# Kernel optimization log

Hardware: AMD Instinct MI355X
Metric: run time of the kernel (lower is better)

The kernel has to match this reference:

```python
"""Hybrid decoder trunk: DEPTH layers of a Griffin-style parallel-branch block.

Each layer:
  h  = RMSNorm_pre(x)
  one combined input projection of h, its columns partitioned into
    [DeltaNet q | k | v | output gate z | beta | decay | SWA q | k | v | merge gate A | merge gate B]
  branch A: gated DeltaNet (causal short conv on q/k/v, per-head decay, chunked delta rule, gated RMSNorm)
  branch B: sliding-window GQA (window 128) with partial rotary and learned per-head sinks, banded blocks
  each branch is up-projected to D_MODEL, merged as sigmoid(gA)*yA + sigmoid(gB)*yB, then one output projection
  x += RMSNorm_post(mix)
  x += RMSNorm_post(W2 relu(W1 RMSNorm_pre(x))^2)
Inputs: x (BATCH, SEQ, D_MODEL) float32, positions (BATCH, SEQ) int32, per-layer weights stacked on a leading DEPTH axis.
Output: (BATCH, SEQ, D_MODEL).
"""
import jax, jax.numpy as jnp
from jax import lax
import numpy as np

D_MODEL = 1024
BATCH = 2
SEQ = 8192
DEPTH = 4

DN_HEADS = 8
DN_DK = 128
DN_DV = 128
DN_CONV = 4
DN_CHUNK = 64
SW_Q_HEADS = 16
SW_KV_HEADS = 2
SW_HEAD_DIM = 64
SW_WINDOW = 128
SW_BLOCK = 128
ROPE_THETA = 500000.0
ROT_DIM = SW_HEAD_DIM // 4
D_FF = 4 * D_MODEL
EPS = 1e-6

DN_QK_W = DN_HEADS * DN_DK
DN_V_W = DN_HEADS * DN_DV
SW_Q_W = SW_Q_HEADS * SW_HEAD_DIM
SW_KV_W = SW_KV_HEADS * SW_HEAD_DIM
IN_SPLITS = [DN_QK_W, DN_QK_W, DN_V_W, DN_V_W, DN_HEADS, DN_HEADS,
             SW_Q_W, SW_KV_W, SW_KV_W, D_MODEL, D_MODEL]
D_IN = sum(IN_SPLITS)
IN_OFFSETS = np.cumsum(IN_SPLITS)[:-1].tolist()


def rmsnorm(x, g):
    xf = x.astype(jnp.float32)
    y = xf * lax.rsqrt(jnp.mean(xf * xf, axis=-1, keepdims=True) + EPS)
    return (y * g.astype(jnp.float32)).astype(x.dtype)


def l2norm(t):
    tf = t.astype(jnp.float32)
    return tf * lax.rsqrt(jnp.sum(tf * tf, axis=-1, keepdims=True) + EPS)


def causal_conv_silu(x, w):
    S = x.shape[1]
    K = w.shape[0]
    xp = jnp.pad(x, ((0, 0), (K - 1, 0), (0, 0)))
    y = sum(xp[:, j:j + S] * w[j] for j in range(K))
    return jax.nn.silu(y)


def gated_delta_rule(q, k, v, g, beta):
    '''Chunked gated delta rule.
    S_t = exp(g_t) S_{t-1} (I - beta_t k_t k_t^T) + beta_t v_t k_t^T ; o_t = S_t q_t
    q,k (B,S,H,dk) f32, v (B,S,H,dv) f32, g,beta (B,S,H) f32 -> (B,S,H,dv) f32'''
    B, S, H, dk = q.shape
    dv = v.shape[-1]
    C = DN_CHUNK
    N = S // C

    def chunks(t):
        return t.reshape(B, N, C, H, -1).transpose(0, 3, 1, 2, 4)

    q, k, v = chunks(q), chunks(k), chunks(v)
    g = g.reshape(B, N, C, H).transpose(0, 3, 1, 2)
    beta = beta.reshape(B, N, C, H).transpose(0, 3, 1, 2)
    g = jnp.cumsum(g, axis=-1)

    idx = jnp.arange(C)
    causal = idx[:, None] >= idx[None, :]
    strict = idx[:, None] > idx[None, :]
    diff = g[..., :, None] - g[..., None, :]
    decay = jnp.where(causal, jnp.exp(jnp.where(causal, diff, 0.0)), 0.0)

    kb = k * beta[..., None]
    L = jnp.where(strict, jnp.einsum('bhnid,bhnjd->bhnij', kb, k) * decay, 0.0)
    u = lax.linalg.triangular_solve(L, v * beta[..., None], left_side=True,
                                    lower=True, unit_diagonal=True)
    w = lax.linalg.triangular_solve(L, kb * jnp.exp(g)[..., None], left_side=True,
                                    lower=True, unit_diagonal=True)
    a_intra = jnp.einsum('bhnid,bhnjd->bhnij', q, k) * decay
    q_dec = q * jnp.exp(g)[..., None]
    g_last = g[..., -1]
    k_dec = k * jnp.exp(g_last[..., None] - g)[..., None]

    def to_front(t):
        return jnp.moveaxis(t, 2, 0)

    xs = (to_front(q_dec), to_front(k_dec), to_front(u), to_front(w),
          to_front(a_intra), jnp.moveaxis(g_last, 2, 0))

    def step(state, inp):
        qd, kd, u_c, w_c, a_c, gl = inp
        v_new = u_c - jnp.einsum('bhcd,bhde->bhce', w_c, state)
        o = (jnp.einsum('bhcd,bhde->bhce', qd, state)
             + jnp.einsum('bhij,bhje->bhie', a_c, v_new))
        state = state * jnp.exp(gl)[..., None, None] + jnp.einsum('bhcd,bhce->bhde', kd, v_new)
        return state, o

    state0 = jnp.zeros((B, H, dk, dv), jnp.float32)
    _, o = lax.scan(step, state0, xs)
    return o.transpose(1, 0, 3, 2, 4).reshape(B, S, H, dv)


def deltanet_branch(q_in, k_in, v_in, z, b_in, a_in, conv_w, a_log, dt_bias, norm_g):
    B, S, _ = q_in.shape
    qkv = causal_conv_silu(jnp.concatenate([q_in, k_in, v_in], axis=-1), conv_w)
    q, k, v = jnp.split(qkv, [DN_QK_W, 2 * DN_QK_W], axis=-1)
    q = l2norm(q.reshape(B, S, DN_HEADS, DN_DK)) * (DN_DK ** -0.5)
    k = l2norm(k.reshape(B, S, DN_HEADS, DN_DK))
    v = v.reshape(B, S, DN_HEADS, DN_DV).astype(jnp.float32)
    beta = jax.nn.sigmoid(b_in.astype(jnp.float32))
    g = -jnp.exp(a_log.astype(jnp.float32)) * jax.nn.softplus(
        a_in.astype(jnp.float32) + dt_bias.astype(jnp.float32))
    o = gated_delta_rule(q, k, v, g, beta)
    o = rmsnorm(o, norm_g) * jax.nn.silu(z.reshape(B, S, DN_HEADS, DN_DV).astype(jnp.float32))
    return o.reshape(B, S, DN_V_W).astype(q_in.dtype)


def partial_rope(x, positions):
    half = ROT_DIM // 2
    inv_freq = ROPE_THETA ** (-jnp.arange(half, dtype=jnp.float32) * (2.0 / ROT_DIM))
    ang = positions.astype(jnp.float32)[..., None] * inv_freq
    cos = jnp.cos(ang)[:, :, None, :]
    sin = jnp.sin(ang)[:, :, None, :]
    xr = x[..., :ROT_DIM].astype(jnp.float32)
    x1, x2 = xr[..., :half], xr[..., half:]
    rot = jnp.concatenate([x1 * cos - x2 * sin, x2 * cos + x1 * sin], axis=-1)
    return jnp.concatenate([rot.astype(x.dtype), x[..., ROT_DIM:]], axis=-1)


def swa_sink_branch(q_in, k_in, v_in, positions, sinks):
    B, S, _ = q_in.shape
    G = SW_Q_HEADS // SW_KV_HEADS
    nb = S // SW_BLOCK
    q = partial_rope(q_in.reshape(B, S, SW_Q_HEADS, SW_HEAD_DIM), positions)
    k = partial_rope(k_in.reshape(B, S, SW_KV_HEADS, SW_HEAD_DIM), positions)
    v = v_in.reshape(B, S, SW_KV_HEADS, SW_HEAD_DIM)

    qb = q.reshape(B, nb, SW_BLOCK, SW_KV_HEADS, G, SW_HEAD_DIM).astype(jnp.float32)

    def band(t):
        tp = jnp.pad(t, ((0, 0), (SW_BLOCK, 0), (0, 0), (0, 0)))
        tb = tp.reshape(B, nb + 1, SW_BLOCK, SW_KV_HEADS, SW_HEAD_DIM)
        return jnp.concatenate([tb[:, :-1], tb[:, 1:]], axis=2)

    kw = band(k).astype(jnp.float32)
    vw = band(v)
    scores = jnp.einsum('bnqhgd,bnkhd->bnhgqk', qb, kw) * (SW_HEAD_DIM ** -0.5)

    qi = jnp.arange(SW_BLOCK)[:, None] + SW_BLOCK
    ki = jnp.arange(2 * SW_BLOCK)[None, :]
    off = qi - ki
    in_band = (off >= 0) & (off < SW_WINDOW)
    blk = jnp.arange(nb)[:, None, None]
    valid = (blk * SW_BLOCK + ki[None] - SW_BLOCK) >= 0
    mask = (in_band[None] & valid)[None, :, None, None]
    scores = jnp.where(mask, scores, -jnp.inf)

    sink = sinks.astype(jnp.float32).reshape(SW_KV_HEADS, G)[None, None, :, :, None, None]
    m = jnp.maximum(jnp.max(scores, axis=-1, keepdims=True), sink)
    p = jnp.exp(scores - m)
    probs = p / (jnp.sum(p, axis=-1, keepdims=True) + jnp.exp(sink - m))
    o = jnp.einsum('bnhgqk,bnkhd->bnqhgd', probs.astype(vw.dtype), vw)
    return o.reshape(B, S, SW_Q_W)


def hybrid_layer(x, positions, pre_mix_g, w_in, dn_conv_w, dn_a_log, dn_dt_bias, dn_norm_g,
                 sw_sinks, w_up_dn, w_up_sw, w_o, post_mix_g, pre_mlp_g, w_ff1, w_ff2,
                 post_mlp_g):
    h = rmsnorm(x, pre_mix_g)
    proj = h @ w_in
    (dn_q, dn_k, dn_v, dn_z, dn_b, dn_a, sw_q, sw_k, sw_v,
     gate_a, gate_b) = jnp.split(proj, IN_OFFSETS, axis=-1)
    y_a = deltanet_branch(dn_q, dn_k, dn_v, dn_z, dn_b, dn_a, dn_conv_w, dn_a_log,
                          dn_dt_bias, dn_norm_g) @ w_up_dn
    y_b = swa_sink_branch(sw_q, sw_k, sw_v, positions, sw_sinks) @ w_up_sw
    mix = (jax.nn.sigmoid(gate_a) * y_a + jax.nn.sigmoid(gate_b) * y_b) @ w_o
    x = x + rmsnorm(mix, post_mix_g)

    h2 = rmsnorm(x, pre_mlp_g)
    ff = jnp.square(jax.nn.relu(h2 @ w_ff1)) @ w_ff2
    return x + rmsnorm(ff, post_mlp_g)


def setup_inputs(seed: int = 0) -> dict:
    key = jax.random.key(seed)
    ks = jax.random.split(key, 20)
    f32 = jnp.float32

    def nrm(k, shape, scale):
        return jax.random.normal(k, shape, f32) * scale

    def gain(k, shape):
        return 1.0 + 0.02 * jax.random.normal(k, shape, f32)

    x = jax.random.normal(ks[0], (BATCH, SEQ, D_MODEL), f32)
    positions = jnp.broadcast_to(jnp.arange(SEQ, dtype=jnp.int32), (BATCH, SEQ))
    dt = jnp.exp(jax.random.uniform(ks[5], (DEPTH, DN_HEADS), f32,
                                    np.log(1e-3), np.log(1e-1)))
    return {
        'x': x,
        'positions': positions,
        'pre_mix_g': gain(ks[1], (DEPTH, D_MODEL)),
        'w_in': nrm(ks[2], (DEPTH, D_MODEL, D_IN), D_MODEL ** -0.5),
        'dn_conv_w': nrm(ks[3], (DEPTH, DN_CONV, 2 * DN_QK_W + DN_V_W), DN_CONV ** -0.5),
        'dn_a_log': jnp.log(jax.random.uniform(ks[4], (DEPTH, DN_HEADS), f32, 1.0, 16.0)),
        'dn_dt_bias': dt + jnp.log(-jnp.expm1(-dt)),
        'dn_norm_g': gain(ks[6], (DEPTH, DN_DV)),
        'sw_sinks': nrm(ks[7], (DEPTH, SW_Q_HEADS), 0.5),
        'w_up_dn': nrm(ks[8], (DEPTH, DN_V_W, D_MODEL), DN_V_W ** -0.5),
        'w_up_sw': nrm(ks[9], (DEPTH, SW_Q_W, D_MODEL), SW_Q_W ** -0.5),
        'w_o': nrm(ks[10], (DEPTH, D_MODEL, D_MODEL), D_MODEL ** -0.5),
        'post_mix_g': gain(ks[11], (DEPTH, D_MODEL)),
        'pre_mlp_g': gain(ks[12], (DEPTH, D_MODEL)),
        'w_ff1': nrm(ks[13], (DEPTH, D_MODEL, D_FF), D_MODEL ** -0.5),
        'w_ff2': nrm(ks[14], (DEPTH, D_FF, D_MODEL), D_FF ** -0.5),
        'post_mlp_g': gain(ks[15], (DEPTH, D_MODEL)),
    }


def reference(x, positions, pre_mix_g, w_in, dn_conv_w, dn_a_log, dn_dt_bias, dn_norm_g,
              sw_sinks, w_up_dn, w_up_sw, w_o, post_mix_g, pre_mlp_g, w_ff1, w_ff2,
              post_mlp_g):
    for l in range(DEPTH):
        x = hybrid_layer(x, positions, pre_mix_g[l], w_in[l], dn_conv_w[l], dn_a_log[l],
                         dn_dt_bias[l], dn_norm_g[l], sw_sinks[l], w_up_dn[l], w_up_sw[l],
                         w_o[l], post_mix_g[l], pre_mlp_g[l], w_ff1[l], w_ff2[l],
                         post_mlp_g[l])
    return x
```

## Files before the change

### kernel.hip

```cpp
#include <hip/hip_runtime.h>
#include <hip/hip_cooperative_groups.h>
#include <cstdio>
#include <cstdint>
namespace cg = cooperative_groups;

namespace pg8 {
#define PG8_LAS __attribute__((address_space(3)))
typedef unsigned short bf16_t;
typedef short bf16x8 __attribute__((ext_vector_type(8)));
typedef float f32x4 __attribute__((ext_vector_type(4)));
typedef unsigned u32x4 __attribute__((ext_vector_type(4)));
constexpr int BM = 256, BK = 64, HALF = 128, HTB = HALF * BK * 2, STAGE_BYTES = 8 * HTB, NXCD = 8, WGM = 8;

__host__ __device__ __forceinline__ int lds_byte(int r, int c) { const int st = (r >> 4) * 2 + (c >> 5), rr = r & 15, cc = c & 31, ob = rr * 64 + cc * 2; return st * 1024 + (ob ^ (((ob >> 9) & 1) << 5)); }
__host__ __device__ __forceinline__ void stage_rc(int b, int& R, int& C) { const int st = b / 1024, sb = b % 1024, swz = sb ^ (((sb >> 9) & 1) << 5); R = (st >> 1) * 16 + swz / 64; C = (st & 1) * 32 + (swz % 64) / 2; }
__host__ __device__ __forceinline__ int perm32(int rho) { const int n = rho >> 4, i = rho & 15; return 8 * (i >> 2) + 4 * n + (i & 3); }

struct Unit { int pm, pn, src; };
struct Gemm { const bf16_t* A; const bf16_t* Bt; const bf16_t* A2; const bf16_t* Bt2; int M, N, K, lda; };

struct StaticOrder {
    int nM, nN, nwg, G, c;
    __host__ __device__ void init(int M, int N, int G_, int c_) { nM = M / BM; nN = N / BM; nwg = nM * nN; G = G_; c = c_; }
    __host__ __device__ bool tile(long L, Unit& u) const {
// ... 477 lines not shown
__device__ __forceinline__ void xcd_barrier_post() {
    if (threadIdx.x == 0) { unsigned* bar = (unsigned*)(wsp() + WS_BAR); (void)xb_add(&bar[XB_XCNT(xb_xcc_id())], 1u); }
}
__device__ __forceinline__ void xcd_barrier_complete(unsigned* bar, unsigned x, unsigned& nloc, unsigned& nx) {
    const unsigned G = gridDim.x * gridDim.y * gridDim.z;
    unsigned sum, cnt, mine, sp = 0u;
    for (;;) {
        sum = 0u; cnt = 0u; mine = 0u;
#pragma unroll
        for (unsigned j = 0; j < 16; ++j) { const unsigned c = xb_ld(&bar[XB_XCNT(j)]); sum += c; cnt += (c > 0u) ? 1u : 0u; mine = (j == x) ? c : mine; }
        if (sum == G) break;
        __builtin_amdgcn_s_sleep(1);
        if ((++sp & 255u) == 0u) { if (xb_ld(&bar[XB_TMO])) break; if (sp > XB_SPIN_CAP) { atomicAdd(&bar[XB_TMO], 1u); break; } }
    }
    nloc = mine > 0u ? mine : 1u; nx = cnt > 0u ? cnt : 1u;
}
__device__ __forceinline__ void grid_bar() {
    asm volatile("s_waitcnt vmcnt(0)" ::: "memory");
    __syncthreads();
    if (threadIdx.x == 0) {
        unsigned* bar = (unsigned*)(wsp() + WS_BAR); const unsigned x = xb_xcc_id();
        volatile LAS unsigned* st = (volatile LAS unsigned*)(lds_base() + LDS_BARST);
        __builtin_amdgcn_s_waitcnt(0);
        unsigned nloc = st[0], nx = st[1];
        if (nloc == 0u) { xcd_barrier_complete(bar, x, nloc, nx); st[0] = nloc; st[1] = nx; }
        const unsigned old = xb_add(&bar[XB_XSUB(x)], 1u);
        const unsigned gen = old / nloc;
        if (old + 1u == (gen + 1u) * nloc) {
            __builtin_amdgcn_fence(__ATOMIC_RELEASE, "agent");
            asm volatile("s_waitcnt vmcnt(0)" ::: "memory");
            const unsigned og = xb_add(&bar[XB_TOP], 1u);
            const unsigned tg = og / nx;
            if (og + 1u == (tg + 1u) * nx) xb_add(&bar[XB_TOPGEN], 1u);
            else XB_SPIN(xb_ld(&bar[XB_TOPGEN]) == tg, bar);
            __builtin_amdgcn_fence(__ATOMIC_ACQUIRE, "agent");
            xb_add(&bar[XB_XGEN(x)], 1u);
            asm volatile("s_waitcnt vmcnt(0)" ::: "memory");
        } else {
            XB_SPIN(xb_ld(&bar[XB_XGEN(x)]) == gen, bar);
            __builtin_amdgcn_fence(__ATOMIC_ACQUIRE, "agent");
            asm volatile("s_waitcnt vmcnt(0)" ::: "memory");
        }
    }
    __syncthreads();
}

__device__ __forceinline__ void sub_bar(unsigned* cnt, unsigned n) {
    asm volatile("s_waitcnt vmcnt(0)" ::: "memory");
    __syncthreads();
    if (threadIdx.x == 0) {
        __builtin_amdgcn_fence(__ATOMIC_RELEASE, "agent");
        asm volatile("s_waitcnt vmcnt(0)" ::: "memory");
        xb_add(cnt, 1u);
        unsigned sp = 0; while (xb_ld(cnt) < n) { __builtin_amdgcn_s_sleep(1); if (++sp > XB_SPIN_CAP) break; }
        __builtin_amdgcn_fence(__ATOMIC_ACQUIRE, "agent");
        asm volatile("s_waitcnt vmcnt(0)" ::: "memory");
    }
    __syncthreads();
}
#define MFMA16(a, b, c) __builtin_amdgcn_mfma_f32_16x16x32_bf16(a, b, c, 0, 0, 0)
constexpr size_t WS_GL = 0, WS_W = 312 * MiB, WS_QD = 344 * MiB, WS_KDT = 376 * MiB, WS_UT = 408 * MiB, WS_AI = 440 * MiB;
typedef LAS unsigned short* lbf;
template <int PMODE>
__device__ __forceinline__ void dn_prep(Frame& F_, int l) {
    Frame F = mkframe();
    const bf16* PROJ = (const bf16*)(wsp() + WS_PROJ);
    lbf QS = (lbf)(F.lds), KS = (lbf)(F.lds + 17408), VT = (lbf)(F.lds + 34816), KGT = (lbf)(F.lds + 53248), KDT = (lbf)(F.lds + 71680), TB = (lbf)(F.lds + 107520);
    LAS float* LM = (LAS float*)(F.lds + 90112); LAS float* GC = (LAS float*)(F.lds + 116736); LAS float* BT = (LAS float*)(F.lds + 116992);
    const int lane = F.lane, wave = F.wave, fr = lane & 15, fq = lane >> 4;
    struct PrepIn { unsigned xr[3][11]; float cw[3][4][2]; bf16 a, b; };
#define PREP_LOAD(X, chx) do { const int ch_ = (chx), h_ = (ch_ >> 7) & 7, n_ = ch_ & 127, m0_ = (ch_ >> 10) * SEQ + n_ * 64; \
        X.a = PROJ[(size_t)(m0_ + lane) * DINP + C_DNA + h_]; X.b = PROJ[(size_t)(m0_ + lane) * DINP + C_DNB + h_]; \
        _Pragma("unroll") for (int ts = 0; ts < 3; ++ts) _Pragma("unroll") for (int j = 0; j < 11; ++j) { const int ii = 8 * wave - 3 + j; \
            X.xr[ts][j] = (n_ * 64 + ii >= 0) ? *(const unsigned*)(PROJ + (size_t)(m0_ + ii) * DINP + ts * 1024 + h_ * 128 + 2 * lane) : 0u; } \
        { const float* cwp = inp(4) + (size_t)l * 4 * 3072 + h_ * 128 + 2 * lane; \
          _Pragma("unroll") for (int ts = 0; ts < 3; ++ts) _Pragma("unroll") for (int j = 0; j < 4; ++j) { X.cw[ts][j][0] = cwp[j * 3072 + ts * 1024]; X.cw[ts][j][1] = cwp[j * 3072 + ts * 1024 + 1]; } } } while (0)
    PrepIn cur; unsigned eat = 0u;
    for (int ch = F.bid; ch < 2048; ch += F.G) {
        const int b = ch >> 10, h = (ch >> 7) & 7, n = ch & 127, m0 = b * SEQ + n * 64;
        PREP_LOAD(cur, ch);
        unsigned touch = 0u;
        if (ch + F.G < 2048 && F.tid < 402) { const int cn = ch + F.G, hn = (cn >> 7) & 7, nn = cn & 127, mn = (cn >> 10) * SEQ + nn * 64; const int rowt = F.tid / 6 - 3, ln = F.tid % 6;
            if (nn * 64 + rowt >= 0) touch = *(const unsigned*)(PROJ + (size_t)(mn + rowt) * DINP + (ln >> 1) * 1024 + hn * 128 + (ln & 1) * 64); }
        const float a_neg = -__expf(inp(5)[l * 8 + h]), dtb = inp(6)[l * 8 + h];
        float gc, beta, gl;
        { const float a_in = bf1(cur.a), b_in = bf1(cur.b);
          const float z = a_in + dtb; const float sp = (z > 20.f) ? z : log1pf(__expf(z)); gc = a_neg * sp;
#pragma unroll
          for (int o = 1; o < 64; o <<= 1) { const float t = __shfl_up(gc, o); if (lane >= o) gc += t; }
          beta = sigmoidf_(b_in); gl = __shfl(gc, 63);
          if (wave == 0) { GC[lane] = gc; BT[lane] = beta; } }
        float sv[8][3][2], pp[16];
#pragma unroll
        for (int rr = 0; rr < 8; ++rr) {
#pragma unroll
            for (int ts = 0; ts < 3; ++ts) { float y0 = 0.f, y1 = 0.f;
#pragma unroll
                for (int j = 0; j < 4; ++j) { const unsigned xw = cur.xr[ts][rr + j]; y0 += cur.cw[ts][j][0] * bflo(xw); y1 += cur.cw[ts][j][1] * bfhi(xw); }
                sv[rr][ts][0] = siluf_(y0); sv[rr][ts][1] = siluf_(y1); }
            pp[2 * rr] = sv[rr][0][0] * sv[rr][0][0] + sv[rr][0][1] * sv[rr][0][1]; pp[2 * rr + 1] = sv[rr][1][0] * sv[rr][1][0] + sv[rr][1][1] * sv[rr][1][1];
        }
        float tot;
        { const bool b5 = (lane & 32) != 0, b4 = (lane & 16) != 0, b3 = (lane & 8) != 0, b2 = (lane & 4) != 0;
          float p8[8], p4[4], p2[2];
#pragma unroll
          for (int k = 0; k < 8; ++k) p8[k] = (b5 ? pp[k + 8] : pp[k]) + __shfl_xor(b5 ? pp[k] : pp[k + 8], 32);
#pragma unroll
          for (int k = 0; k < 4; ++k) p4[k] = (b4 ? p8[k + 4] : p8[k]) + __shfl_xor(b4 ? p8[k] : p8[k + 4], 16);
#pragma unroll
          for (int k = 0; k < 2; ++k) p2[k] = (b3 ? p4[k + 2] : p4[k]) + __shfl_xor(b3 ? p4[k] : p4[k + 2], 8);
          tot = (b2 ? p2[1] : p2[0]) + __shfl_xor(b2 ? p2[0] : p2[1], 4);
          tot += __shfl_xor(tot, 2); tot += __shfl_xor(tot, 1); }
        unsigned kg[2][4], kd[2][4], vb[2][4];
#pragma unroll
        for (int rr = 0; rr < 8; ++rr) {
            const int i = 8 * wave + rr;
            const float gci = __int_as_float(__builtin_amdgcn_readlane(__float_as_int(gc), i)), bi = __int_as_float(__builtin_amdgcn_readlane(__float_as_int(beta), i));
            const float scq = rsqrtf(__int_as_float(__builtin_amdgcn_readlane(__float_as_int(tot), 8 * rr)) + EPS) * 0.08838834764831845f;
            const float sck = rsqrtf(__int_as_float(__builtin_amdgcn_readlane(__float_as_int(tot), 8 * rr + 4)) + EPS);
            const float q0 = sv[rr][0][0] * scq, q1 = sv[rr][0][1] * scq, k0 = sv[rr][1][0] * sck, k1 = sv[rr][1][1] * sck, v0 = sv[rr][2][0], v1 = sv[rr][2][1];
            const float eg = __expf(gci), egl = __expf(gl - gci);
            *(LAS unsigned*)(QS + i * 136 + 2 * lane) = pk2(q0, q1); *(LAS unsigned*)(KS + i * 136 + 2 * lane) = pk2(k0, k1);
            *(unsigned*)((bf16*)(wsp() + WS_QD) + (size_t)ch * 8192 + ((((i >> 4) * 4 + (lane >> 4)) * 64 + ((lane >> 2) & 3) * 16 + (i & 15)) * 8 + 2 * (lane & 3))) = pk2(q0 * eg, q1 * eg);
            const unsigned g0 = f2bf(k0 * bi * eg), g1 = f2bf(k1 * bi * eg), d0 = f2bf(k0 * egl), d1 = f2bf(k1 * egl), u0 = f2bf(v0 * bi), u1 = f2bf(v1 * bi);
            if (rr & 1) { kg[0][rr >> 1] |= g0 << 16; kg[1][rr >> 1] |= g1 << 16; kd[0][rr >> 1] |= d0 << 16; kd[1][rr >> 1] |= d1 << 16; vb[0][rr >> 1] |= u0 << 16; vb[1][rr >> 1] |= u1 << 16; }
            else { kg[0][rr >> 1] = g0; kg[1][rr >> 1] = g1; kd[0][rr >> 1] = d0; kd[1][rr >> 1] = d1; vb[0][rr >> 1] = u0; vb[1][rr >> 1] = u1; }
        }
#pragma unroll
        for (int c = 0; c < 2; ++c) {
            *(LAS v4u*)(KGT + (2 * lane + c) * 72 + 8 * wave) = (v4u){kg[c][0], kg[c][1], kg[c][2], kg[c][3]};
            *(LAS v4u*)(KDT + (2 * lane + c) * 72 + 8 * wave) = (v4u){kd[c][0], kd[c][1], kd[c][2], kd[c][3]};
            *(LAS v4u*)(VT + (2 * lane + c) * 72 + 8 * wave) = (v4u){vb[c][0], vb[c][1], vb[c][2], vb[c][3]};
        }
        __syncthreads();
        if (PMODE == 2) continue;
        { const int ti = wave >> 1;
          bf16x8 kfi[4], qfi[4];
#pragma unroll
          for (int ks = 0; ks < 4; ++ks) { kfi[ks] = *(const LAS bf16x8*)(KS + (16 * ti + fr) * 136 + 32 * ks + 8 * fq); qfi[ks] = *(const LAS bf16x8*)(QS + (16 * ti + fr) * 136 + 32 * ks + 8 * fq); }
#pragma unroll
          for (int tt = 0; tt < 2; ++tt) { const int tj = 2 * (wave & 1) + tt;
              f32x4 akk = {0.f, 0.f, 0.f, 0.f}, aqk = {0.f, 0.f, 0.f, 0.f};
#pragma unroll
              for (int ks = 0; ks < 4; ++ks) { const bf16x8 kfj = *(const LAS bf16x8*)(KS + (16 * tj + fr) * 136 + 32 * ks + 8 * fq); akk = MFMA16(kfi[ks], kfj, akk); aqk = MFMA16(kfj, qfi[ks], aqk); }
              { const int j = 16 * tj + fr; const float gcj = GC[j];
#pragma unroll
                for (int r = 0; r < 4; ++r) { const int i = 16 * ti + 4 * fq + r; LM[i * 68 + j] = (i > j) ? BT[i] * akk[r] * __expf(GC[i] - gcj) : 0.f; } }
              { const int i = 16 * ti + fr; const float gci = GC[i]; float v[4];
#pragma unroll
                for (int r = 0; r < 4; ++r) { const int j = 16 * tj + 4 * fq + r; v[r] = (i >= j) ? aqk[r] * __expf(gci - GC[j]) : 0.f; }
                v2u w; w.x = pk2(v[0], v[1]); w.y = pk2(v[2], v[3]);
                *(v2u*)((bf16*)(wsp() + WS_AI) + (size_t)ch * 4096 + (((ti * 2 + (tj >> 1)) * 64 + ((2 * tj + (fq >> 1)) & 3) * 16 + fr) * 8 + 4 * (fq & 1))) = w; } } }
        __syncthreads();
        if (wave == 0 && PMODE != 1) {
            float x[64]; float lanef = (float)lane; asm volatile("" : "+v"(lanef)); LAS float* LMv = LM; asm volatile("" : "+v"(LMv));
#pragma unroll
            for (int i = 0; i < 64; ++i) x[i] = 0.f;
#pragma unroll
            for (int i = 0; i < 64; ++i) {
                float a0 = fmaxf(0.f, 1.f - fabsf(lanef - (float)i)), a1 = 0.f, a2 = 0.f, a3 = 0.f;
#pragma unroll
                for (int j4 = 0; j4 < (i + 3) / 4; ++j4) { const f32x4 Lv = *(const LAS f32x4*)(LMv + i * 68 + 4 * j4);
                    a0 -= Lv.x * x[4 * j4]; a1 -= Lv.y * x[4 * j4 + 1]; a2 -= Lv.z * x[4 * j4 + 2]; a3 -= Lv.w * x[4 * j4 + 3]; }
                x[i] = (a0 + a1) + (a2 + a3);
            }
#pragma unroll
            for (int i = 0; i < 64; ++i) TB[i * 72 + lane] = (bf16)f2bf(x[i]);
        }
        __syncthreads();
        eat ^= touch;
        { const int ti = wave & 3;
          bf16x8 tf[2];
#pragma unroll
          for (int ks = 0; ks < 2; ++ks) tf[ks] = *(const LAS bf16x8*)(TB + (16 * ti + fr) * 72 + 32 * ks + 8 * fq);
#pragma unroll
          for (int q4 = 0; q4 < 4; ++q4) { const int te = (wave >> 2) * 4 + q4;
              f32x4 au = {0.f, 0.f, 0.f, 0.f}, aw = {0.f, 0.f, 0.f, 0.f};
#pragma unroll
              for (int ks = 0; ks < 2; ++ks) { const bf16x8 vf = *(const LAS bf16x8*)(VT + (16 * te + fr) * 72 + 32 * ks + 8 * fq), gf = *(const LAS bf16x8*)(KGT + (16 * te + fr) * 72 + 32 * ks + 8 * fq);
                  au = MFMA16(tf[ks], vf, au); aw = MFMA16(gf, tf[ks], aw); }
              v2u w; w.x = pk2(au[0], au[1]); w.y = pk2(au[2], au[3]);
              *(v2u*)((bf16*)(wsp() + WS_UT) + (size_t)ch * 8192 + ((te * 4 + ti) * 64 + lane) * 4) = w;
              w.x = pk2(aw[0], aw[1]); w.y = pk2(aw[2], aw[3]);
              *(v2u*)((bf16*)(wsp() + WS_W) + (size_t)ch * 8192 + (((ti * 4 + (te >> 1)) * 64 + ((2 * te + (fq >> 1)) & 3) * 16 + fr) * 8 + 4 * (fq & 1))) = w; }
          { const int d = F.tid >> 2, part = F.tid & 3; const LAS v4u* src = (const LAS v4u*)((LAS unsigned char*)KDT + d * 144 + part * 32);
            bf16* dstb = (bf16*)(wsp() + WS_KDT) + (size_t)ch * 8192 + (((d >> 4) * 2 + (part >> 1)) * 64 + (2 * (part & 1)) * 16 + (d & 15)) * 8; *(v4u*)dstb = src[0]; *(v4u*)(dstb + 128) = src[1]; }
          if (F.tid == 0) ((float*)(wsp() + WS_GL))[ch] = gl; }
        __syncthreads();
    }
    if (eat == 0x12345u && fq == 77) GC[0] = 1.f;
}
#undef PREP_LOAD
struct DnSetC { bf16x8 wf[4], qf[4], af[2]; v2u ut[2]; };
struct DnSetS { bf16x8 kf[2][2]; float gl; unsigned pf; };
template <int MODE>
__device__ __forceinline__ void dn_scan(Frame& F_, int sid) {
    Frame F = mkframe();
    const int bh = sid >> 2, slice = sid & 3, b = bh >> 3, h = bh & 7;
    const int lane = F.lane, wave = F.wave, fr = lane & 15, fq = lane >> 4;
    lbf ST = (lbf)(F.lds); lbf VT2 = (lbf)(F.lds + 8704);
    for (int i = F.tid; i < (8704 + 4608) / 4; i += NTHR) ((LAS unsigned*)F.lds)[i] = 0u;
    const bf16* pW = (const bf16*)(wsp() + WS_W) + (size_t)bh * 128 * 8192; const bf16* pQ = (const bf16*)(wsp() + WS_QD) + (size_t)bh * 128 * 8192;
    const bf16* pA = (const bf16*)(wsp() + WS_AI) + (size_t)bh * 128 * 4096; const bf16* pK = (const bf16*)(wsp() + WS_KDT) + (size_t)bh * 128 * 8192;
    const bf16* pU = (const bf16*)(wsp() + WS_UT) + (size_t)bh * 128 * 8192; const float* pG = (const float*)(wsp() + WS_GL) + bh * 128;
    bf16* pO = (bf16*)(wsp() + WS_XN) + (size_t)b * SEQ * D + h * 128 + 32 * slice;
    short eat = 0;
    __syncthreads();
    if (wave < 4) {
        const int mi = wave;
        const unsigned oW = (mi * 4 * 64 + lane) * 8, oA = (mi * 2 * 64 + lane) * 8, oU = ((2 * slice) * 4 + mi) * 256 + lane * 4, oO = (16 * mi + fr) * D + 4 * fq;
#define DNC_LOAD(X, nn) do { const int c_ = (nn) < 128 ? (nn) : 127; \
            X.ut[0] = *(const v2u*)(pU + (size_t)c_ * 8192 + oU); X.ut[1] = *(const v2u*)(pU + (size_t)c_ * 8192 + oU + 1024); \
            _Pragma("unroll") for (int ks = 0; ks < 4; ++ks) { X.wf[ks] = *(const bf16x8*)(pW + (size_t)c_ * 8192 + (oW + 512 * ks)); X.qf[ks] = *(const bf16x8*)(pQ + (size_t)c_ * 8192 + (oW + 512 * ks)); } \
            _Pragma("unroll") for (int ks = 0; ks < 2; ++ks) X.af[ks] = *(const bf16x8*)(pA + (size_t)c_ * 4096 + (oA + 512 * ks)); } while (0)
#define DNC_STEP(X, nn) do { \
            f32x4 c1[2], c2[2]; \
            _Pragma("unroll") for (int ni = 0; ni < 2; ++ni) { c1[ni] = (f32x4){0.f, 0.f, 0.f, 0.f}; c2[ni] = (f32x4){0.f, 0.f, 0.f, 0.f}; \
                _Pragma("unroll") for (int ks = 0; ks < 4; ++ks) { const bf16x8 sf = *(const LAS bf16x8*)(ST + (16 * ni + fr) * 136 + 32 * ks + 8 * fq); c1[ni] = MFMA16(X.wf[ks], sf, c1[ni]); c2[ni] = MFMA16(sf, X.qf[ks], c2[ni]); } \
                v2u w_; w_.x = pk2(bflo(X.ut[ni].x) - c1[ni][0], bfhi(X.ut[ni].x) - c1[ni][1]); w_.y = pk2(bflo(X.ut[ni].y) - c1[ni][2], bfhi(X.ut[ni].y) - c1[ni][3]); \
                *(LAS v2u*)(VT2 + (16 * ni + fr) * 72 + 16 * mi + 4 * fq) = w_; } \
            __syncthreads(); \
            _Pragma("unroll") for (int ni = 0; ni < 2; ++ni) { \
                _Pragma("unroll") for (int ks = 0; ks < 2; ++ks) { const bf16x8 vf = *(const LAS bf16x8*)(VT2 + (16 * ni + fr) * 72 + 32 * ks + 8 * fq); c2[ni] = MFMA16(vf, X.af[ks], c2[ni]); } \
                v2u w_; w_.x = pk2(c2[ni][0], c2[ni][1]); w_.y = pk2(c2[ni][2], c2[ni][3]); if (MODE == 0) *(v2u*)(pO + (size_t)(nn) * 64 * D + oO + 16 * ni) = w_; } \
            __syncthreads(); } while (0)
        DnSetC SA, SB, SC;
        DNC_LOAD(SA, 0); DNC_LOAD(SB, 1);
        for (int n = 0; n < 126; n += 3) {
            DNC_LOAD(SC, n + 2); __builtin_amdgcn_sched_barrier(0); DNC_STEP(SA, n); __builtin_amdgcn_sched_barrier(0);
            DNC_LOAD(SA, n + 3); __builtin_amdgcn_sched_barrier(0); DNC_STEP(SB, n + 1); __builtin_amdgcn_sched_barrier(0);
            DNC_LOAD(SB, n + 4); __builtin_amdgcn_sched_barrier(0); DNC_STEP(SC, n + 2); __builtin_amdgcn_sched_barrier(0);
        }
        DNC_STEP(SA, 126); DNC_STEP(SB, 127);
#undef DNC_LOAD
#undef DNC_STEP
    } else {
        const int dq = wave - 4;
        f32x4 accS[2][2];
#pragma unroll
        for (int k = 0; k < 2; ++k)
#pragma unroll
            for (int ni = 0; ni < 2; ++ni) accS[k][ni] = (f32x4){0.f, 0.f, 0.f, 0.f};
        const int lt = F.tid - 256, li = slice * 112 + lt; const bool toucher = lt < 144;
        const bf16* pfBase = (lt >= 112) ? pU + 2048 * slice + (lt - 112) * 64 : (li < 128) ? pW + li * 64 : (li < 256) ? pQ + (li - 128) * 64 : (li < 384) ? pK + (li - 256) * 64 : pA + (li - 384) * 64;
        const unsigned pfStride = (lt >= 112 || li < 384) ? 8192u : 4096u;
        const unsigned oK = (2 * dq * 2 * 64 + lane) * 8;
#define DNS_LOAD(X, nn) do { const int c_ = (nn) < 128 ? (nn) : 127; eat ^= (short)X.pf; X.gl = pG[c_]; \
            _Pragma("unroll") for (int ks = 0; ks < 2; ++ks) { X.kf[0][ks] = *(const bf16x8*)(pK + (size_t)c_ * 8192 + (oK + 512 * ks)); X.kf[1][ks] = *(const bf16x8*)(pK + (size_t)c_ * 8192 + (oK + 1024 + 512 * ks)); } \
            { const int c2_ = (nn) + 2 < 128 ? (nn) + 2 : 127; X.pf = toucher ? *(const unsigned*)(pfBase + (size_t)c2_ * pfStride) : 0u; } } while (0)
#define DNS_STEP(X, nn) do { \
            const float egl = __expf(X.gl); \
            __syncthreads(); \
            _Pragma("unroll") for (int ni = 0; ni < 2; ++ni) { bf16x8 vf[2]; \
                _Pragma("unroll") for (int ks = 0; ks < 2; ++ks) vf[ks] = *(const LAS bf16x8*)(VT2 + (16 * ni + fr) * 72 + 32 * ks + 8 * fq); \
                _Pragma("unroll") for (int k = 0; k < 2; ++k) { accS[k][ni] = accS[k][ni] * egl; \
                    _Pragma("unroll") for (int ks = 0; ks < 2; ++ks) accS[k][ni] = MFMA16(X.kf[k][ks], vf[ks], accS[k][ni]); \
                    v2u w_; w_.x = pk2(accS[k][ni][0], accS[k][ni][1]); w_.y = pk2(accS[k][ni][2], accS[k][ni][3]); \
                    *(LAS v2u*)(ST + (16 * ni + fr) * 136 + 16 * (2 * dq + k) + 4 * fq) = w_; } } \
            __syncthreads(); } while (0)
        DnSetS SA, SB, SC; SA.pf = 0u; SB.pf = 0u; SC.pf = 0u;
        DNS_LOAD(SA, 0); DNS_LOAD(SB, 1);
        for (int n = 0; n < 126; n += 3) {
            DNS_LOAD(SC, n + 2); __builtin_amdgcn_sched_barrier(0); DNS_STEP(SA, n); __builtin_amdgcn_sched_barrier(0);
            DNS_LOAD(SA, n + 3); __builtin_amdgcn_sched_barrier(0); DNS_STEP(SB, n + 1); __builtin_amdgcn_sched_barrier(0);
            DNS_LOAD(SB, n + 4); __builtin_amdgcn_sched_barrier(0); DNS_STEP(SC, n + 2); __builtin_amdgcn_sched_barrier(0);
        }
        DNS_STEP(SA, 126); DNS_STEP(SB, 127);
#undef DNS_LOAD
#undef DNS_STEP
    }
    if (eat == 12345 && fq == 77) VT2[0] = (bf16)eat;
}
__device__ __forceinline__ void rope16(v4u& w0, v4u& w1, const float* rp) {
    float x[8], y[8];
#pragma unroll
    for (int j = 0; j < 4; ++j) { x[2 * j] = bflo(w0[j]); x[2 * j + 1] = bfhi(w0[j]); y[2 * j] = bflo(w1[j]); y[2 * j + 1] = bfhi(w1[j]); }
    const f32x4 c0 = *(const f32x4*)rp, c1 = *(const f32x4*)(rp + 4), s0 = *(const f32x4*)(rp + 8), s1 = *(const f32x4*)(rp + 12);
    float c[8] = {c0.x, c0.y, c0.z, c0.w, c1.x, c1.y, c1.z, c1.w}, s[8] = {s0.x, s0.y, s0.z, s0.w, s1.x, s1.y, s1.z, s1.w};
#pragma unroll
    for (int j = 0; j < 8; ++j) { const float a = x[j], bb = y[j]; x[j] = a * c[j] - bb * s[j]; y[j] = bb * c[j] + a * s[j]; }
#pragma unroll
    for (int j = 0; j < 4; ++j) { w0[j] = pk2(x[2 * j], x[2 * j + 1]); w1[j] = pk2(y[2 * j], y[2 * j + 1]); }
}
__device__ __forceinline__ void swa_mfma(Frame& F_, int l, int nskip) {
    Frame F = mkframe();
    bf16* PROJ = (bf16*)(wsp() + WS_PROJ); const float* ROPE = (const float*)(wsp() + WS_ROPE);
    lbf KL = (lbf)(F.lds), VTL = (lbf)(F.lds + 29952), QL = (lbf)(F.lds + 57600 + F.wave * 9216);
    const int tid = F.tid, lane = F.lane, wave = F.wave, fr = lane & 15, fq = lane >> 4;
    for (int unit = F.bid - nskip; unit < 512; unit += F.G - nskip) {
        const int b = unit >> 8, kvh = (unit >> 7) & 1, q0 = (unit & 127) * 64;
        for (int task = tid; task < 208 * 4; task += NTHR) { const int kl = task >> 2, seg = task & 3, tk = q0 - 128 + kl; v4u w0 = {0u, 0u, 0u, 0u}, w1 = {0u, 0u, 0u, 0u};
            if (kl < 192 && tk >= 0) { const int mk = b * SEQ + tk; const v4u* p = (const v4u*)(PROJ + (size_t)mk * DINP + C_SWK + kvh * 64 + 16 * seg); w0 = p[0]; w1 = p[1];
                if (seg == 0) rope16(w0, w1, ROPE + mk * 16); }
            *(LAS v4u*)(KL + kl * 72 + 16 * seg) = w0; *(LAS v4u*)(KL + kl * 72 + 16 * seg + 8) = w1; }
        for (int task = tid; task < 192 * 8; task += NTHR) { const int kl = task >> 3, seg = task & 7, tk = q0 - 128 + kl; v4u w = {0u, 0u, 0u, 0u};
            if (tk >= 0) w = *(const v4u*)(PROJ + (size_t)(b * SEQ + tk) * DINP + C_SWV + kvh * 64 + 8 * seg);
#pragma unroll
            for (int j = 0; j < 4; ++j) { VTL[(8 * seg + 2 * j) * 216 + kl] = (bf16)(w[j] & 0xffffu); VTL[(8 * seg + 2 * j + 1) * 216 + kl] = (bf16)(w[j] >> 16); } }
        for (int i = tid; i < 1024; i += NTHR) VTL[(i >> 4) * 216 + 192 + (i & 15)] = 0;
        { const int mq = b * SEQ + q0 + lane; const v4u* qp = (const v4u*)(PROJ + (size_t)mq * DINP + C_SWQ + (kvh * 8 + wave) * 64);
          v4u w[8];
#pragma unroll
          for (int i = 0; i < 8; ++i) w[i] = qp[i];
          rope16(w[0], w[1], ROPE + mq * 16);
#pragma unroll
          for (int i = 0; i < 8; ++i) { v4u o;
#pragma unroll
              for (int j = 0; j < 4; ++j) o[j] = pk2(bflo(w[i][j]) * 0.125f, bfhi(w[i][j]) * 0.125f);
              *(LAS v4u*)(QL + lane * 72 + 8 * i) = o; } }
        __syncthreads();
        const float sink = inp(8)[l * 16 + kvh * 8 + wave];
#pragma unroll 1
        for (int qt = 0; qt < 4; ++qt) {
            bf16x8 qf[2];
#pragma unroll
            for (int ks = 0; ks < 2; ++ks) qf[ks] = *(const LAS bf16x8*)(QL + (16 * qt + fr) * 72 + 32 * ks + 8 * fq);
            f32x4 st[10];
#pragma unroll
            for (int t = 0; t < 10; ++t) { st[t] = (f32x4){0.f, 0.f, 0.f, 0.f};
#pragma unroll
// ... 304 lines not shown
```

Measured before the change: 4.360 ms.

## Split 64x64 triangular inverse into two parallel 32x32 solves plus block combine

The serial forward-substitution inverse of the 64x64 unit lower-triangular chunk matrix, done by a single wave, becomes a block inversion. Two waves each invert one 32x32 diagonal block in parallel, and the off-diagonal block is formed as -T22 * L21 * T11 with two small all-thread matrix products through LDS. This shortens the serial dependency chain in the chunk prep, at the cost of two extra barriers and new LDS scratch at a fixed offset, which could overlap other buffers.

```diff
diff --git a/kernel.hip b/kernel.hip
--- a/kernel.hip
+++ b/kernel.hip
@@ -653,20 +653,48 @@
                 v2u w; w.x = pk2(v[0], v[1]); w.y = pk2(v[2], v[3]);
                 *(v2u*)((bf16*)(wsp() + WS_AI) + (size_t)ch * 4096 + (((ti * 2 + (tj >> 1)) * 64 + ((2 * tj + (fq >> 1)) & 3) * 16 + fr) * 8 + 4 * (fq & 1))) = w; } } }
         __syncthreads();
-        if (wave == 0 && PMODE != 1) {
-            float x[64]; float lanef = (float)lane; asm volatile("" : "+v"(lanef)); LAS float* LMv = LM; asm volatile("" : "+v"(LMv));
-#pragma unroll
-            for (int i = 0; i < 64; ++i) x[i] = 0.f;
-#pragma unroll
-            for (int i = 0; i < 64; ++i) {
-                float a0 = fmaxf(0.f, 1.f - fabsf(lanef - (float)i)), a1 = 0.f, a2 = 0.f, a3 = 0.f;
-#pragma unroll
-                for (int j4 = 0; j4 < (i + 3) / 4; ++j4) { const f32x4 Lv = *(const LAS f32x4*)(LMv + i * 68 + 4 * j4);
-                    a0 -= Lv.x * x[4 * j4]; a1 -= Lv.y * x[4 * j4 + 1]; a2 -= Lv.z * x[4 * j4 + 2]; a3 -= Lv.w * x[4 * j4 + 3]; }
-                x[i] = (a0 + a1) + (a2 + a3);
+        {
+            LAS float* T11f = (LAS float*)(F.lds + 117248); LAS float* T22f = T11f + 1056; LAS float* Mf = T22f + 1056;
+            if (wave < 2 && PMODE != 1) {
+                const int cl = lane & 31;
+                float x[32]; float clf = (float)cl; asm volatile("" : "+v"(clf));
+                LAS float* Lh = LM + (32 * wave) * 68 + 32 * wave; asm volatile("" : "+v"(Lh));
+#pragma unroll
+                for (int i = 0; i < 32; ++i) x[i] = 0.f;
+#pragma unroll
+                for (int i = 0; i < 32; ++i) {
+                    float a0 = fmaxf(0.f, 1.f - fabsf(clf - (float)i)), a1 = 0.f, a2 = 0.f, a3 = 0.f;
+#pragma unroll
+                    for (int j4 = 0; j4 < (i + 3) / 4; ++j4) { const f32x4 Lv = *(const LAS f32x4*)(Lh + i * 68 + 4 * j4);
+                        a0 -= Lv.x * x[4 * j4]; a1 -= Lv.y * x[4 * j4 + 1]; a2 -= Lv.z * x[4 * j4 + 2]; a3 -= Lv.w * x[4 * j4 + 3]; }
+                    x[i] = (a0 + a1) + (a2 + a3);
+                }
+                if (lane < 32) {
+                    LAS float* tf = (wave ? T22f : T11f) + cl; asm volatile("" : "+v"(tf));
+                    lbf tb = TB + (32 * wave) * 72 + 32 * wave + cl; asm volatile("" : "+v"(tb));
+#pragma unroll
+                    for (int i = 0; i < 32; ++i) { tf[i * 33] = x[i]; tb[i * 72] = (bf16)f2bf(x[i]); }
+                } else if (wave == 0) {
+                    lbf tz = TB + 32 + cl; asm volatile("" : "+v"(tz));
+#pragma unroll
+                    for (int i = 0; i < 32; ++i) tz[i * 72] = 0;
+                }
             }
-#pragma unroll
-            for (int i = 0; i < 64; ++i) TB[i * 72 + lane] = (bf16)f2bf(x[i]);
+            __syncthreads();
+            const int ti2 = F.tid >> 5, c2 = F.tid & 31;
+            if (PMODE != 1) {
+                float m0 = 0.f, m1 = 0.f;
+#pragma unroll 8
+                for (int k = 0; k < 32; ++k) { const float t = T11f[k * 33 + c2]; m0 += LM[(32 + ti2) * 68 + k] * t; m1 += LM[(48 + ti2) * 68 + k] * t; }
+                Mf[ti2 * 33 + c2] = m0; Mf[(ti2 + 16) * 33 + c2] = m1;
+            }
+            __syncthreads();
+            if (PMODE != 1) {
+                float t0 = 0.f, t1 = 0.f;
+#pragma unroll 8
+                for (int k = 0; k < 32; ++k) { const float mm = Mf[k * 33 + c2]; t0 -= T22f[ti2 * 33 + k] * mm; t1 -= T22f[(ti2 + 16) * 33 + k] * mm; }
+                TB[(32 + ti2) * 72 + c2] = (bf16)f2bf(t0); TB[(48 + ti2) * 72 + c2] = (bf16)f2bf(t1);
+            }
         }
         __syncthreads();
         eat ^= touch;
```

New measurement: 4.284 ms. Within noise of the previous version (-1.8%).
